# Performance work log

Hardware: AMD Instinct MI355X
Metric: run time of the kernel (lower is better)

The kernel has to match this reference:

```python
"""Hybrid autoregressive decoder trunk with parallel head groups in every layer (Hymba-style).

Each layer: RMSNorm -> one combined input projection whose columns are split among four
causal token-mixer head groups (Conformer conv module, DeepSeek-V3 multi-head latent
attention, multi-scale causal pooling, chunked gMLP spatial gating). Each group's output is
RMSNorm'd, the groups are concatenated and sent through one output projection, then added
to the residual. A pre-normed dense squared-ReLU MLP follows. One final RMSNorm.

Inputs:  x (BATCH, SEQ, D_MODEL) float32, positions (BATCH, SEQ) int32, per-layer weights
         stacked on a leading DEPTH axis.
Output:  (BATCH, SEQ, D_MODEL).
"""
import jax, jax.numpy as jnp
from jax import lax

D_MODEL = 1024
BATCH = 8
SEQ = 4096
DEPTH = 4

N_GROUPS = 4
GROUP_WIDTH = D_MODEL // N_GROUPS
D_MIX = N_GROUPS * GROUP_WIDTH
CONV_KERNEL = 31
MLA_HEADS = 4
MLA_NOPE = 64
MLA_ROPE = 32
MLA_V = GROUP_WIDTH // MLA_HEADS
MLA_Q_RANK = 192
MLA_KV_RANK = 128
ROPE_BASE = 10000.0
ATTN_BLOCK = 128
POOL_WINDOWS = (2, 4, 8, 16)
POOL_CH = GROUP_WIDTH // len(POOL_WINDOWS)
GMLP_HEADS = 4
GMLP_HEAD_DIM = GROUP_WIDTH // GMLP_HEADS
GMLP_CHUNK = 128
D_FF = 4 * D_MODEL
NORM_EPS = 1e-6

D_CONV_IN = 2 * GROUP_WIDTH
D_MLA_IN = MLA_Q_RANK + MLA_KV_RANK + MLA_ROPE
D_POOL_IN = GROUP_WIDTH
D_GMLP_IN = 2 * GROUP_WIDTH
D_IN = D_CONV_IN + D_MLA_IN + D_POOL_IN + D_GMLP_IN


def rms_norm(x, g):
    xf = x.astype(jnp.float32)
    y = xf * lax.rsqrt(jnp.mean(xf * xf, axis=-1, keepdims=True) + NORM_EPS)
    return (y * g.astype(jnp.float32)).astype(x.dtype)


def layer_norm(x, g, b):
    xf = x.astype(jnp.float32)
    mu = jnp.mean(xf, axis=-1, keepdims=True)
    var = jnp.mean(jnp.square(xf - mu), axis=-1, keepdims=True)
    y = (xf - mu) * lax.rsqrt(var + NORM_EPS)
    return (y * g.astype(jnp.float32) + b.astype(jnp.float32)).astype(x.dtype)


def rope_tables(positions):
    inv_freq = ROPE_BASE ** (-jnp.arange(0, MLA_ROPE, 2, dtype=jnp.float32) / MLA_ROPE)
    ang = positions.astype(jnp.float32)[..., None] * inv_freq
    return jnp.cos(ang), jnp.sin(ang)


def apply_rope(x, cos, sin):
    xf = x.astype(jnp.float32)
    x1, x2 = jnp.split(xf, 2, axis=-1)
    return jnp.concatenate([x1 * cos - x2 * sin, x2 * cos + x1 * sin], axis=-1).astype(x.dtype)


def conv_module(z, dw_w, dw_b, ln_g, ln_b, pw_w):
    a, g = jnp.split(z, 2, axis=-1)
    y = a * jax.nn.sigmoid(g)
    y = lax.conv_general_dilated(
        y, dw_w[:, None, :], window_strides=(1,), padding=[(CONV_KERNEL - 1, 0)],
        dimension_numbers=('NWC', 'WIO', 'NWC'), feature_group_count=GROUP_WIDTH) + dw_b
    y = jax.nn.silu(layer_norm(y, ln_g, ln_b))
    return y @ pw_w


def causal_block_attention(q, k, v):
    b, s, h, dk = q.shape
    n_blk = s // ATTN_BLOCK
    scale = dk ** -0.5
    q_blocks = q.reshape(b, n_blk, ATTN_BLOCK, h, dk).transpose(1, 0, 2, 3, 4)
    key_pos = jnp.arange(s)

    def attend(args):
        q_blk, blk = args
        scores = jnp.einsum('bqhd,bkhd->bhqk', q_blk, k).astype(jnp.float32) * scale
        query_pos = blk * ATTN_BLOCK + jnp.arange(ATTN_BLOCK)
        mask = key_pos[None, :] <= query_pos[:, None]
        probs = jax.nn.softmax(jnp.where(mask, scores, -jnp.inf), axis=-1).astype(v.dtype)
        return jnp.einsum('bhqk,bkhd->bqhd', probs, v)

    out = lax.map(attend, (q_blocks, jnp.arange(n_blk)))
    return out.transpose(1, 0, 2, 3, 4).reshape(b, s, h, v.shape[-1])


def latent_attention(z, cos, sin, q_norm_g, w_uq, kv_norm_g, w_ukv):
    b, s, _ = z.shape
    c_q, c_kv, k_rope = jnp.split(z, (MLA_Q_RANK, MLA_Q_RANK + MLA_KV_RANK), axis=-1)
    q = (rms_norm(c_q, q_norm_g) @ w_uq).reshape(b, s, MLA_HEADS, MLA_NOPE + MLA_ROPE)
    kv = (rms_norm(c_kv, kv_norm_g) @ w_ukv).reshape(b, s, MLA_HEADS, MLA_NOPE + MLA_V)
    q_nope, q_rope = jnp.split(q, (MLA_NOPE,), axis=-1)
    k_nope, v = jnp.split(kv, (MLA_NOPE,), axis=-1)
    q_rope = apply_rope(q_rope, cos[:, :, None, :], sin[:, :, None, :])
    k_rope = apply_rope(k_rope, cos, sin)[:, :, None, :]
    q = jnp.concatenate([q_nope, q_rope], axis=-1)
    k = jnp.concatenate([k_nope, jnp.broadcast_to(k_rope, (b, s, MLA_HEADS, MLA_ROPE))], axis=-1)
    return causal_block_attention(q, k, v).reshape(b, s, MLA_HEADS * MLA_V)


def multiscale_pool(z, pool_w, pool_scale):
    b, s, c = z.shape
    zf = z.astype(jnp.float32)
    csum = jnp.concatenate([jnp.zeros((b, 1, c), jnp.float32), jnp.cumsum(zf, axis=1)], axis=1)
    t = jnp.arange(s)
    outs = []
    for g, w in enumerate(POOL_WINDOWS):
        sl = slice(g * POOL_CH, (g + 1) * POOL_CH)
        lo = jnp.maximum(t + 1 - w, 0)
        win_sum = csum[:, 1:, sl] - csum[:, lo, sl]
        count = jnp.minimum(t + 1, w).astype(jnp.float32)
        y = win_sum / count[None, :, None] - zf[..., sl]
        outs.append(jnp.einsum('bsc,cd->bsd', y, pool_w[g].astype(jnp.float32)))
    return (jnp.concatenate(outs, axis=-1) * pool_scale.astype(jnp.float32)).astype(z.dtype)


def spatial_gating(z, norm_g, ws, bs):
    b, s, _ = z.shape
    u, v = jnp.split(z, 2, axis=-1)
    v = rms_norm(v, norm_g).reshape(b, s // GMLP_CHUNK, GMLP_CHUNK, GMLP_HEADS, GMLP_HEAD_DIM)
    causal = jnp.tril(jnp.ones((GMLP_CHUNK, GMLP_CHUNK), dtype=ws.dtype))
    gate = jnp.einsum('hij,bnjhd->bnihd', ws * causal, v) + bs.T[None, None, :, :, None]
    return u * gate.reshape(b, s, GROUP_WIDTH)


def setup_inputs(seed: int = 0) -> dict:
    key = jax.random.key(seed)
    ks = jax.random.split(key, 24)

    def normal(k, shape, scale):
        return jax.random.normal(k, shape, jnp.float32) * scale

    def gain(k, shape):
        return 1.0 + normal(k, shape, 0.05)

    positions = (jnp.arange(SEQ, dtype=jnp.int32)[None, :]
                 + jax.random.randint(ks[1], (BATCH, 1), 0, 1024, dtype=jnp.int32))
    return {
        'x': normal(ks[0], (BATCH, SEQ, D_MODEL), 1.0),
        'positions': positions,
        'mix_norm_g': gain(ks[2], (DEPTH, D_MODEL)),
        'w_in': normal(ks[3], (DEPTH, D_MODEL, D_IN), D_MODEL ** -0.5),
        'conv_dw_w': normal(ks[4], (DEPTH, CONV_KERNEL, GROUP_WIDTH), CONV_KERNEL ** -0.5),
        'conv_dw_b': normal(ks[5], (DEPTH, GROUP_WIDTH), 0.02),
        'conv_ln_g': gain(ks[6], (DEPTH, GROUP_WIDTH)),
        'conv_ln_b': normal(ks[7], (DEPTH, GROUP_WIDTH), 0.02),
        'conv_pw_w': normal(ks[8], (DEPTH, GROUP_WIDTH, GROUP_WIDTH), GROUP_WIDTH ** -0.5),
        'mla_q_norm_g': gain(ks[9], (DEPTH, MLA_Q_RANK)),
        'mla_w_uq': normal(ks[10], (DEPTH, MLA_Q_RANK, MLA_HEADS * (MLA_NOPE + MLA_ROPE)), MLA_Q_RANK ** -0.5),
        'mla_kv_norm_g': gain(ks[11], (DEPTH, MLA_KV_RANK)),
        'mla_w_ukv': normal(ks[12], (DEPTH, MLA_KV_RANK, MLA_HEADS * (MLA_NOPE + MLA_V)), MLA_KV_RANK ** -0.5),
        'pool_w': normal(ks[13], (DEPTH, len(POOL_WINDOWS), POOL_CH, POOL_CH), POOL_CH ** -0.5),
        'pool_scale': gain(ks[14], (DEPTH, GROUP_WIDTH)),
        'gmlp_norm_g': gain(ks[15], (DEPTH, GROUP_WIDTH)),
        'gmlp_ws': normal(ks[16], (DEPTH, GMLP_HEADS, GMLP_CHUNK, GMLP_CHUNK), GMLP_CHUNK ** -0.5),
        'gmlp_bs': 1.0 + normal(ks[17], (DEPTH, GMLP_HEADS, GMLP_CHUNK), 0.1),
        'group_norm_g': gain(ks[18], (DEPTH, N_GROUPS, GROUP_WIDTH)),
        'w_out': normal(ks[19], (DEPTH, D_MIX, D_MODEL), D_MIX ** -0.5),
        'ffn_norm_g': gain(ks[20], (DEPTH, D_MODEL)),
        'w_ff1': normal(ks[21], (DEPTH, D_MODEL, D_FF), D_MODEL ** -0.5),
        'w_ff2': normal(ks[22], (DEPTH, D_FF, D_MODEL), D_FF ** -0.5),
        'final_norm_g': gain(ks[23], (D_MODEL,)),
    }


def reference(x, positions, mix_norm_g, w_in, conv_dw_w, conv_dw_b, conv_ln_g, conv_ln_b, conv_pw_w,
              mla_q_norm_g, mla_w_uq, mla_kv_norm_g, mla_w_ukv, pool_w, pool_scale,
              gmlp_norm_g, gmlp_ws, gmlp_bs, group_norm_g, w_out, ffn_norm_g, w_ff1, w_ff2,
              final_norm_g):
    cos, sin = rope_tables(positions)
    split_at = (D_CONV_IN, D_CONV_IN + D_MLA_IN, D_CONV_IN + D_MLA_IN + D_POOL_IN)
    h = x
    for l in range(DEPTH):
        z = rms_norm(h, mix_norm_g[l]) @ w_in[l]
        z_conv, z_mla, z_pool, z_gmlp = jnp.split(z, split_at, axis=-1)
        o_conv = conv_module(z_conv, conv_dw_w[l], conv_dw_b[l], conv_ln_g[l], conv_ln_b[l], conv_pw_w[l])
        o_mla = latent_attention(z_mla, cos, sin, mla_q_norm_g[l], mla_w_uq[l], mla_kv_norm_g[l], mla_w_ukv[l])
        o_pool = multiscale_pool(z_pool, pool_w[l], pool_scale[l])
        o_gmlp = spatial_gating(z_gmlp, gmlp_norm_g[l], gmlp_ws[l], gmlp_bs[l])
        mixed = jnp.concatenate([rms_norm(o_conv, group_norm_g[l, 0]), rms_norm(o_mla, group_norm_g[l, 1]),
                                 rms_norm(o_pool, group_norm_g[l, 2]), rms_norm(o_gmlp, group_norm_g[l, 3])],
                                axis=-1)
        h = h + mixed @ w_out[l]
        f = jnp.square(jax.nn.relu(rms_norm(h, ffn_norm_g[l]) @ w_ff1[l]))
        h = h + f @ w_ff2[l]
    return rms_norm(h, final_norm_g)
```

## Files before the change

### kernel.hip

```cpp
#include <hip/hip_runtime.h>
#include <hip/hip_cooperative_groups.h>
#include <cstdio>
namespace cg = cooperative_groups;
#ifndef DUP_MASK
#define DUP_MASK 0
#endif
#ifndef MIX_MASK
#define MIX_MASK 15
#endif
#ifndef PH_MASK
#define PH_MASK 127
#endif

#define LAS __attribute__((address_space(3)))
typedef unsigned short bf16_t;
typedef short bf16x8 __attribute__((ext_vector_type(8)));
typedef short bf16x4 __attribute__((ext_vector_type(4)));
typedef float f32x4 __attribute__((ext_vector_type(4)));
typedef float f32x2 __attribute__((ext_vector_type(2)));
typedef float f32x16 __attribute__((ext_vector_type(16)));
typedef unsigned u32x4 __attribute__((ext_vector_type(4)));
typedef unsigned u32x2 __attribute__((ext_vector_type(2)));

constexpr int M_TOK = 32768, DM = 1024, SEQ = 4096, DEPTH = 4;
// ... 72 lines not shown
    static_assert(N == 2 || N == 4 || N == 5 || N == 6 || N == 8 || N == 16, "pin size");
    if constexpr (N == 2) asm volatile("" : "+v"(b[0]), "+v"(b[1]));
    else if constexpr (N == 4) asm volatile("" : "+v"(b[0]), "+v"(b[1]), "+v"(b[2]), "+v"(b[3]));
    else if constexpr (N == 5) asm volatile("" : "+v"(b[0]), "+v"(b[1]), "+v"(b[2]), "+v"(b[3]), "+v"(b[4]));
    else if constexpr (N == 6) asm volatile("" : "+v"(b[0]), "+v"(b[1]), "+v"(b[2]), "+v"(b[3]), "+v"(b[4]), "+v"(b[5]));
    else if constexpr (N == 8) asm volatile("" : "+v"(b[0]), "+v"(b[1]), "+v"(b[2]), "+v"(b[3]), "+v"(b[4]), "+v"(b[5]), "+v"(b[6]), "+v"(b[7]));
    else asm volatile("" : "+v"(b[0]), "+v"(b[1]), "+v"(b[2]), "+v"(b[3]), "+v"(b[4]), "+v"(b[5]), "+v"(b[6]), "+v"(b[7]), "+v"(b[8]), "+v"(b[9]), "+v"(b[10]), "+v"(b[11]), "+v"(b[12]), "+v"(b[13]), "+v"(b[14]), "+v"(b[15]));
}
template <int N> __device__ __forceinline__ void ldfr(u32x4 (&b)[N], const bf16_t* ptr) {
#pragma unroll
    for (int ks = 0; ks < N; ++ks) b[ks] = *(const u32x4*)(ptr + 32 * ks);
}
__device__ __forceinline__ float rsq(float x) { return __builtin_amdgcn_rsqf(x); }


namespace pg8 {
constexpr int BM = 256, BK = 64, HALF = 128, HTB = HALF * BK * 2, STAGE_BYTES = 8 * HTB, NXCD = 8, WGM = 8;
__host__ __device__ __forceinline__ int lds_byte(int r, int c) { const int st = (r >> 4) * 2 + (c >> 5), rr = r & 15, cc = c & 31, ob = rr * 64 + cc * 2; return st * 1024 + (ob ^ (((ob >> 9) & 1) << 5)); }
__host__ __device__ __forceinline__ void stage_rc(int b, int& R, int& C) { const int st = b / 1024, sb = b % 1024, swz = sb ^ (((sb >> 9) & 1) << 5); R = (st >> 1) * 16 + swz / 64; C = (st & 1) * 32 + (swz % 64) / 2; }
__host__ __device__ __forceinline__ int perm32(int rho) { const int n = rho >> 4, i = rho & 15; return 8 * (i >> 2) + 4 * n + (i & 3); }
struct Unit { int pm, pn; };
struct Gemm { const bf16_t* A; const bf16_t* Bt; int M, N, K; };
struct StaticOrder {
    int nM, nN, nwg, G, c;
    __host__ __device__ void init(int M, int N, int G_, int c_) { nM = M / BM; nN = N / BM; nwg = nM * nN; G = G_; c = c_; }
    __host__ __device__ bool next(int i, Unit& u) const {
        const long L = (long)i * G + c; if (L >= nwg) return false;
        int wgid = (int)L; { const int q = nwg / NXCD, r = nwg % NXCD, xcd = wgid % NXCD, off = wgid / NXCD; wgid = (xcd < r ? xcd * (q + 1) : r * (q + 1) + (xcd - r) * q) + off; }
        const int nig = WGM * nN, gid = wgid / nig, fm = gid * WGM, gsz = (nM - fm) < WGM ? (nM - fm) : WGM;
        u.pm = fm + ((wgid % nig) % gsz); u.pn = (wgid % nig) / gsz; return true;
    }
};

struct OrderA {
    StaticOrder base; int c, G;
    __host__ __device__ void init(int M, int G_, int c_) { base.init(M, 6 * BM, G_, c_); c = c_; G = G_; }
    __host__ __device__ bool next(int i, Unit& u) const {
        const int nr = (base.nwg + G - 1) / G;
        if (i < nr) return base.next(i, u);
        const int j = (i - nr) * G + c; if (j >= base.nM) return false;
        u.pm = j; u.pn = 6; return true;
    }
};

__device__ __forceinline__ float row_rs(const float* ssq, int row) {
    const f32x4* p = (const f32x4*)(ssq + (size_t)row * 16);
    const f32x4 a = p[0], b = p[1], c = p[2], d = p[3];
    const float s = ((a[0] + a[1]) + (a[2] + a[3])) + ((b[0] + b[1]) + (b[2] + b[3])) + ((c[0] + c[1]) + (c[2] + c[3])) + ((d[0] + d[1]) + (d[2] + d[3]));
    return 1.0f / sqrtf(s * (1.0f / DM) + EPS);
}
template <int ACT  , bool HALF_LAST_ = false> struct EpiScaleBf16 {
    static constexpr bool PERM = true, HALF_LAST = HALF_LAST_;
    bf16_t* O; int ldc; const LAS float* rstab;
    __device__ __forceinline__ void operator()(const f32x4 (&acc)[2][2][4][2], const Unit& u, int ui, int wr, int wc, int fr, int fq) const {
        const int lrow0 = wr * 64 + fr, row0 = u.pm * BM + lrow0, col0 = u.pn * BM + wc * 32 + 8 * fq;
        float rsv[2][4];
#pragma unroll
        for (int ai = 0; ai < 2; ++ai)
#pragma unroll
            for (int m = 0; m < 4; ++m) rsv[ai][m] = rstab[ui * 256 + lrow0 + ai * HALF + m * 16];
#pragma unroll
        for (int ai = 0; ai < 2; ++ai)
#pragma unroll
            for (int m = 0; m < 4; ++m) {
                const int row = row0 + ai * HALF + m * 16; const float rs = rsv[ai][m];
                bf16_t* rowp = O + (size_t)row * ldc + col0;
#pragma unroll
                for (int bj = 0; bj < 2; ++bj) {
                    if (HALF_LAST && bj == 1 && u.pn == 6) continue;
                    f32x4 v0 = acc[ai][bj][m][0] * rs, v1 = acc[ai][bj][m][1] * rs;
                    if (ACT == 1) {
#pragma unroll
                        for (int j = 0; j < 4; ++j) { const float a = fmaxf(v0[j], 0.f), b = fmaxf(v1[j], 0.f); v0[j] = a * a; v1[j] = b * b; }
                    }
                    u32x4 w; w.x = pk2(v0[0], v0[1]); w.y = pk2(v0[2], v0[3]); w.z = pk2(v1[0], v1[1]); w.w = pk2(v1[2], v1[3]);
                    *(u32x4*)(rowp + bj * HALF) = w;
                }
            }
    }
};
template <class Sched>
__device__ __forceinline__ void build_rs_table(LAS float* rstab, const Sched& S, const float* ssq) {
    int tid = threadIdx.x; asm volatile("" : "+v"(tid));
    Unit u;
#pragma unroll 1
    for (int i0 = 0; i0 < 16; i0 += 8) {
        f32x4 pv[4][4]; bool ok[4];
#pragma unroll
        for (int q = 0; q < 4; ++q) { const int i = i0 + 2 * q + (tid >> 8); ok[q] = S.next(i, u);
            const f32x4* pp = (const f32x4*)(ssq + (size_t)((ok[q] ? u.pm : 0) * BM + (tid & 255)) * 16);
#pragma unroll
            for (int j = 0; j < 4; ++j) pv[q][j] = pp[j]; }
#pragma unroll
        for (int q = 0; q < 4; ++q) { const int i = i0 + 2 * q + (tid >> 8);
            const f32x4 a = pv[q][0], b = pv[q][1], c = pv[q][2], d = pv[q][3];
            const float sm = ((a[0] + a[1]) + (a[2] + a[3])) + ((b[0] + b[1]) + (b[2] + b[3])) + ((c[0] + c[1]) + (c[2] + c[3])) + ((d[0] + d[1]) + (d[2] + d[3]));
            if (ok[q]) rstab[i * 256 + (tid & 255)] = 1.0f / sqrtf(sm * (1.0f / DM) + EPS); }
    }
    __syncthreads();
}
struct EpiResidual {
    static constexpr bool PERM = true, HALF_LAST = false;
    bf16_t* hb; float* ssq;
    __device__ __forceinline__ void operator()(const f32x4 (&acc)[2][2][4][2], const Unit& u, int  , int wr, int wc, int fr, int fq) const {
        const int row0 = u.pm * BM + wr * 64 + fr, col0 = u.pn * BM + wc * 32 + 8 * fq;
        u32x4 rv[2][2];
#pragma unroll
        for (int bj = 0; bj < 2; ++bj) rv[0][bj] = *(const u32x4*)(hb + (size_t)row0 * DM + col0 + bj * HALF);
#pragma unroll
        for (int g = 0; g < 8; ++g) {
            const int ai = g >> 2, m = g & 3;
            const int row = row0 + ai * HALF + m * 16; const size_t off = (size_t)row * DM + col0; float s = 0.f;
            if (g < 7) { const int g1 = g + 1; const size_t off1 = (size_t)(row0 + (g1 >> 2) * HALF + (g1 & 3) * 16) * DM + col0;
#pragma unroll
                for (int bj = 0; bj < 2; ++bj) rv[g1 & 1][bj] = *(const u32x4*)(hb + off1 + bj * HALF); }
#pragma unroll
            for (int bj = 0; bj < 2; ++bj) {
                const u32x4 r = rv[g & 1][bj]; const f32x4 a0 = acc[ai][bj][m][0], a1 = acc[ai][bj][m][1];
                u32x4 o; o.x = pk2(bf_lo(r.x) + a0[0], bf_hi(r.x) + a0[1]); o.y = pk2(bf_lo(r.y) + a0[2], bf_hi(r.y) + a0[3]);
                o.z = pk2(bf_lo(r.z) + a1[0], bf_hi(r.z) + a1[1]); o.w = pk2(bf_lo(r.w) + a1[2], bf_hi(r.w) + a1[3]);
                *(u32x4*)(hb + off + bj * HALF) = o;
#pragma unroll
                for (int e = 0; e < 4; ++e) { const float x0 = bf_lo(o[e]), x1 = bf_hi(o[e]); s += x0 * x0 + x1 * x1; }
            }
            s += __shfl_xor(s, 16); s += __shfl_xor(s, 32);
            if (fq == 0) ssq[(size_t)row * 16 + u.pn * 4 + wc] = s;
        }
    }
};

template <class Epi, class Sched>
__device__ __forceinline__ void gemm_phase(LAS unsigned char* lds, const Gemm g, const Sched& S, const Epi& E) {
    int tid = threadIdx.x; asm volatile("" : "+v"(tid));
    const int wid = __builtin_amdgcn_readfirstlane(tid >> 6), lane = tid & 63, wr = wid >> 2, wc = wid & 3, fr = lane & 15, fq = lane >> 4;
    const int K = g.K, nt = K / BK;
    unsigned voffA[2], voffB[2];
#pragma unroll
    for (int i = 0; i < 2; ++i) { int R, C; stage_rc(tid * 16 + i * 8192, R, C); const int Rb = Epi::PERM ? ((R & ~31) + perm32(R & 31)) : R;
        voffA[i] = (unsigned)(R * K + C) * 2u; voffB[i] = (unsigned)(Rb * K + C) * 2u; }
    const size_t kstep = (size_t)(BK * 2);
    const size_t hstep = (size_t)HALF * K * 2;
    const size_t tstep = 2 * hstep;
    const unsigned ldsw = (unsigned)wid * 1024u;
    const int aoff = lds_byte(wr * 64 + fr, fq * 8), boff = lds_byte(wc * 32 + fr, fq * 8);
#define PG8_SA(b, h) (((b) * 2 + (h)) * HTB)
#define PG8_SB(b, h) ((4 + (b) * 2 + (h)) * HTB)
#define PG8_STAGE(bufoff, gbase, voff) do { _Pragma("unroll") for (int _i = 0; _i < 2; ++_i) \
        __builtin_amdgcn_global_load_lds((const unsigned*)((const char*)(gbase) + (voff)[_i]), (LAS unsigned*)(lds + (bufoff) + ldsw + _i * 8192), 16, 0, 0); } while (0)
#define PG8_LDA(dst, b, h) do { _Pragma("unroll") for (int m = 0; m < 4; ++m) _Pragma("unroll") for (int k = 0; k < 2; ++k) dst[m][k] = *(const LAS bf16x8*)(lds + PG8_SA(b, h) + aoff + m * 2048 + k * 1024); } while (0)
#define PG8_LDB(dst, b, h) do { _Pragma("unroll") for (int n = 0; n < 2; ++n) _Pragma("unroll") for (int k = 0; k < 2; ++k) dst[n][k] = *(const LAS bf16x8*)(lds + PG8_SB(b, h) + boff + n * 2048 + k * 1024); } while (0)
#define PG8_MMA(ai, bj, At, Bt) do { __builtin_amdgcn_s_setprio(1); _Pragma("unroll") for (int m = 0; m < 4; ++m) _Pragma("unroll") for (int n = 0; n < 2; ++n) _Pragma("unroll") for (int k = 0; k < 2; ++k) \
        acc[ai][bj][m][n] = __builtin_amdgcn_mfma_f32_16x16x32_bf16(Bt[n][k], At[m][k], acc[ai][bj][m][n], 0, 0, 0); __builtin_amdgcn_s_setprio(0); } while (0)
#define PG8_WAIT_V(n) asm volatile("s_waitcnt vmcnt(" #n ")" ::: "memory")
#define PG8_WAIT_L(n) asm volatile("s_waitcnt lgkmcnt(" #n ")" ::: "memory")
#define PG8_BAR __builtin_amdgcn_s_barrier()
#define PG8_SCHED __builtin_amdgcn_sched_barrier(0)
#define PG8_IFFULL(x) do { if constexpr (Epi::HALF_LAST) { if (!halfu) { x; } } else { x; } } while (0)
    Unit cur, nxt; int ui = 0;
    if (!S.next(0, cur)) return;
    f32x4 acc[2][2][4][2];
#pragma unroll
    for (int a = 0; a < 2; ++a)
#pragma unroll
        for (int b = 0; b < 2; ++b)
#pragma unroll
            for (int m = 0; m < 4; ++m)
#pragma unroll
                for (int n = 0; n < 2; ++n) acc[a][b][m][n] = (f32x4){0.f, 0.f, 0.f, 0.f};
    bf16x8 At[4][2], B0[2][2], B1[2][2];
    const char* cA = (const char*)g.A + (size_t)cur.pm * tstep; const char* cB = (const char*)g.Bt + (size_t)cur.pn * tstep;
    PG8_STAGE(PG8_SB(0, 0), cB, voffB); PG8_STAGE(PG8_SA(0, 0), cA, voffA); PG8_STAGE(PG8_SB(0, 1), cB + hstep, voffB); PG8_STAGE(PG8_SA(0, 1), cA + hstep, voffA);
    if (wr == 1) PG8_BAR;
    PG8_WAIT_V(4); PG8_BAR;
    PG8_STAGE(PG8_SB(1, 0), cB + kstep, voffB); PG8_STAGE(PG8_SA(1, 0), cA + kstep, voffA); PG8_STAGE(PG8_SB(1, 1), cB + hstep + kstep, voffB);
    PG8_WAIT_V(6); PG8_BAR;
    for (;;) {
        const bool has_next = S.next(ui + 1, nxt);
        const bool halfu = Epi::HALF_LAST && cur.pn == 6; (void)halfu;
        const char* nA = has_next ? (const char*)g.A + (size_t)nxt.pm * tstep : cA; const char* nB = has_next ? (const char*)g.Bt + (size_t)nxt.pn * tstep : cB;
        for (int t = 0; t < nt; t += 2) {
            const bool last = (t == nt - 2);
            const char* a1 = cA + (size_t)(t + 1) * kstep;
            const char* a2 = last ? nA : cA + (size_t)(t + 2) * kstep; const char* b2 = last ? nB : cB + (size_t)(t + 2) * kstep;
            const char* a3 = a2 + kstep; const char* b3 = b2 + kstep;
            PG8_LDB(B0, 0, 0); PG8_SCHED; PG8_LDA(At, 0, 0); PG8_STAGE(PG8_SA(1, 1), a1 + hstep, voffA);
            PG8_WAIT_L(8); PG8_BAR; PG8_WAIT_L(0); PG8_MMA(0, 0, At, B0); PG8_BAR; PG8_SCHED;
            PG8_IFFULL(PG8_LDB(B1, 0, 1)); PG8_STAGE(PG8_SB(0, 0), b2, voffB);
            PG8_BAR; PG8_WAIT_L(0); PG8_IFFULL(PG8_MMA(0, 1, At, B1)); PG8_BAR;
            PG8_LDA(At, 0, 1); PG8_STAGE(PG8_SA(0, 0), a2, voffA);
            PG8_BAR; PG8_WAIT_L(0); PG8_MMA(1, 0, At, B0); PG8_BAR; PG8_SCHED;
            PG8_STAGE(PG8_SB(0, 1), b2 + hstep, voffB);
            PG8_WAIT_V(6); PG8_BAR; PG8_IFFULL(PG8_MMA(1, 1, At, B1)); PG8_BAR;
            PG8_LDB(B0, 1, 0); PG8_SCHED; PG8_LDA(At, 1, 0); PG8_STAGE(PG8_SA(0, 1), a2 + hstep, voffA);
            PG8_WAIT_L(8); PG8_BAR; PG8_WAIT_L(0); PG8_MMA(0, 0, At, B0); PG8_BAR; PG8_SCHED;
            PG8_IFFULL(PG8_LDB(B1, 1, 1)); PG8_STAGE(PG8_SB(1, 0), b3, voffB);
            PG8_BAR; PG8_WAIT_L(0); PG8_IFFULL(PG8_MMA(0, 1, At, B1)); PG8_BAR;
            PG8_LDA(At, 1, 1); PG8_STAGE(PG8_SA(1, 0), a3, voffA);
            PG8_BAR; PG8_WAIT_L(0); PG8_MMA(1, 0, At, B0); PG8_BAR; PG8_SCHED;
            PG8_STAGE(PG8_SB(1, 1), b3 + hstep, voffB);
            PG8_WAIT_V(6); PG8_BAR; PG8_IFFULL(PG8_MMA(1, 1, At, B1)); PG8_BAR;
        }
        E(acc, cur, ui, wr, wc, fr, fq);
        if (!has_next) break;
#pragma unroll
        for (int a = 0; a < 2; ++a)
#pragma unroll
            for (int b = 0; b < 2; ++b)
#pragma unroll
                for (int m = 0; m < 4; ++m)
#pragma unroll
                    for (int n = 0; n < 2; ++n) acc[a][b][m][n] = (f32x4){0.f, 0.f, 0.f, 0.f};
        cur = nxt; cA = nA; cB = nB; ++ui;
    }
    PG8_WAIT_V(0);
    if (wr == 0) PG8_BAR;
    PG8_BAR;
#undef PG8_SA
#undef PG8_SB
#undef PG8_STAGE
#undef PG8_LDA
#undef PG8_LDB
#undef PG8_MMA
#undef PG8_WAIT_V
#undef PG8_WAIT_L
#undef PG8_BAR
#undef PG8_SCHED
#undef PG8_IFFULL
}
}

__device__ __forceinline__ void pinf8(float (&v)[32], int o) {
    asm volatile("" : "+v"(v[o]), "+v"(v[o + 1]), "+v"(v[o + 2]), "+v"(v[o + 3]), "+v"(v[o + 4]), "+v"(v[o + 5]), "+v"(v[o + 6]), "+v"(v[o + 7]));
}
__device__ __forceinline__ void transpose_item(const float* W, int N, const float* kscale, const float* nscale, bf16_t* WT, int ldk, LAS float* scr, int item, int lane) {
    const int nblk = N / 32, kb = item / nblk, nb = item % nblk, k0 = 64 * kb, n0 = 32 * nb;
    const int c = lane & 7;
    float v[32];
    const float* src = W + (size_t)(k0 + (lane >> 5)) * N + n0 + (lane & 31);
#pragma unroll
    for (int i = 0; i < 32; ++i) v[i] = src[(size_t)(2 * i) * N];
    f32x4 ks0 = (f32x4){1.f, 1.f, 1.f, 1.f}, ks1 = ks0;
    if (kscale) { ks0 = *(const f32x4*)(kscale + k0 + 8 * c); ks1 = *(const f32x4*)(kscale + k0 + 8 * c + 4); }
    float nsv[4];
#pragma unroll
    for (int j = 0; j < 4; ++j) nsv[j] = nscale ? nscale[n0 + (lane >> 3) + 8 * j] : 1.0f;
    pinf8(v, 0); pinf8(v, 8); pinf8(v, 16); pinf8(v, 24);
#pragma unroll
    for (int i = 0; i < 32; ++i) scr[(2 * i + (lane >> 5)) * 33 + (lane & 31)] = v[i];
    asm volatile("s_waitcnt lgkmcnt(0)" ::: "memory");
#pragma unroll
    for (int j = 0; j < 4; ++j) { const int n = (lane >> 3) + 8 * j; const LAS float* s = scr + (8 * c) * 33 + n; const float ns = nsv[j];
        u32x4 o; o.x = pk2(s[0 * 33] * ks0[0] * ns, s[1 * 33] * ks0[1] * ns); o.y = pk2(s[2 * 33] * ks0[2] * ns, s[3 * 33] * ks0[3] * ns);
        o.z = pk2(s[4 * 33] * ks1[0] * ns, s[5 * 33] * ks1[1] * ns); o.w = pk2(s[6 * 33] * ks1[2] * ns, s[7 * 33] * ks1[3] * ns);
        *(u32x4*)(WT + (size_t)(n0 + n) * ldk + k0 + 8 * c) = o; }
    asm volatile("s_waitcnt lgkmcnt(0)" ::: "memory");
}

__device__ __forceinline__ void phase_prologue(KP p, LAS unsigned char* lds) {
    int tid = threadIdx.x; asm volatile("" : "+v"(tid));
    const int lane = tid & 63, wave = tid >> 6;
// ... 214 lines not shown
    {
        f32x4 acc[8][3];
        wgemm<6, 3>(acc, CQ + fr * CQLD + 8 * fq, CQLD, (const bf16_t*)(ws + OFF_UQ + l * SZ_UQ) + (size_t)(48 * w + fr) * 192 + 8 * fq, 192);
        const int head = (3 * w) / 6, d0 = 16 * ((3 * w) % 6);
        u32x4 csn[16];
        if (w & 1) {
#pragma unroll
            for (int mt = 0; mt < 8; ++mt) { const float* rt = (const float*)(ws + OFF_ROPE) + (size_t)(c0 + 16 * mt + fr) * 32 + 4 * fq; csn[2 * mt] = *(const u32x4*)rt; csn[2 * mt + 1] = *(const u32x4*)(rt + 16); }
            pin(csn);
        }
#pragma unroll
        for (int mt = 0; mt < 8; ++mt) {
            const float rs = RSQ[16 * mt + fr];
            f32x4 a0 = acc[mt][0] * rs, a1 = acc[mt][1] * rs, a2 = acc[mt][2] * rs;
            if (w & 1) { const f32x4 cs = __builtin_bit_cast(f32x4, csn[2 * mt]), sn = __builtin_bit_cast(f32x4, csn[2 * mt + 1]); const f32x4 x1 = a1, x2 = a2; a1 = x1 * cs - x2 * sn; a2 = x2 * cs + x1 * sn; }
            bf16_t* qd = (bf16_t*)(ws + OFF_Q) + ((size_t)(bidx * 4 + head) * SEQ + s0 + 16 * mt + fr) * 96 + d0 + 4 * fq;
            u32x2 o; o.x = pk2(a0[0], a0[1]); o.y = pk2(a0[2], a0[3]); *(u32x2*)(qd) = o;
            o.x = pk2(a1[0], a1[1]); o.y = pk2(a1[2], a1[3]); *(u32x2*)(qd + 16) = o;
            o.x = pk2(a2[0], a2[1]); o.y = pk2(a2[2], a2[3]); *(u32x2*)(qd + 32) = o;
        }
    }
#pragma unroll 1
    for (int pz = 0; pz < 2; ++pz) {
        f32x4 acc[8][2];
        wgemm<4, 2>(acc, CK + fr * CKLD + 8 * fq, CKLD, (const bf16_t*)(ws + OFF_UKV + l * SZ_UKV) + (size_t)(64 * w + 32 * pz + fr) * 128 + 8 * fq, 128);
        const int head = w >> 1;
#pragma unroll
        for (int mt = 0; mt < 8; ++mt) {
            const float rs = RSK[16 * mt + fr]; const int spos = s0 + 16 * mt + fr;
#pragma unroll
            for (int n = 0; n < 2; ++n) {
                const f32x4 a = acc[mt][n] * rs; const unsigned p0 = pk2(a[0], a[1]), p1 = pk2(a[2], a[3]);
                if ((w & 1) == 0) { u32x2 o; o.x = p0; o.y = p1; *(u32x2*)((bf16_t*)(ws + OFF_K) + ((size_t)(bidx * 4 + head) * SEQ + spos) * 96 + 16 * (2 * pz + n) + 4 * fq) = o; }
                else { bf16_t* vv = (bf16_t*)(ws + OFF_VT) + ((size_t)(bidx * 4 + head) * 64 + 16 * (2 * pz + n) + 4 * fq) * SEQ + spos;
                    vv[0] = (bf16_t)(p0 & 0xffff); vv[SEQ] = (bf16_t)(p0 >> 16); vv[2 * SEQ] = (bf16_t)(p1 & 0xffff); vv[3 * SEQ] = (bf16_t)(p1 >> 16); }
            }
        }
    }
    __syncthreads();
    {
        u32x4 zv[9];
#pragma unroll
        for (int i = 0; i < 9; ++i) { int q = tid + 512 * i; q = q < 143 * 32 ? q : 143 * 32 - 1; const int r = q >> 5, pc = q & 31; const int rr = (s0 - 15 + r >= 0) ? (c0 - 15 + r) : c0;
            zv[i] = *(const u32x4*)(zb + (size_t)rr * DIN_P + ZC_POOL + 8 * pc); }
        { u32x4 (&z8)[8] = *(u32x4 (*)[8])&zv[0]; pin(z8); }
#pragma unroll
        for (int i = 0; i < 9; ++i) { const int q = tid + 512 * i; if (q < 143 * 32) *(LAS u32x4*)(ZP + (q >> 5) * YLD + 8 * (q & 31)) = zv[i]; }
    }
    __syncthreads();
#pragma unroll
    for (int i = 0; i < 8; ++i) {
        const int g = i & 3, W = 2 << g, idx = tid + 512 * (i >> 2), r = idx >> 3, pc = 8 * g + (idx & 7);
        const int spos = s0 + r; const int cnt = (spos + 1) < W ? (spos + 1) : W; const float inv = 1.0f / (float)cnt;
        const LAS bf16_t* zp = ZP + (r + 15) * YLD + 8 * pc;
        float sum[8];
#pragma unroll
        for (int e = 0; e < 8; ++e) sum[e] = 0.f;
        const u32x4 self = *(const LAS u32x4*)zp;
#pragma unroll
        for (int j = 0; j < W; ++j) { const u32x4 v = *(const LAS u32x4*)(zp - j * YLD); const float m = j < cnt ? 1.f : 0.f;
#pragma unroll
            for (int e = 0; e < 4; ++e) { sum[2 * e] += m * bf_lo(v[e]); sum[2 * e + 1] += m * bf_hi(v[e]); } }
        u32x4 yv;
#pragma unroll
        for (int e = 0; e < 4; ++e) yv[e] = pk2(sum[2 * e] * inv - bf_lo(self[e]), sum[2 * e + 1] * inv - bf_hi(self[e]));
        *(LAS u32x4*)(YP + r * YLD + 8 * pc) = yv;
    }
// ... 93 lines not shown
    for (int i = 0; i < 3; ++i) { const int q = tid + 512 * i; rk[i] = *(const u32x4*)(Kg + (size_t)(q / 12) * 96 + 8 * (q % 12)); }
#pragma unroll
    for (int i = 0; i < 2; ++i) { const int q = tid + 512 * i; rv[i] = *(const u32x4*)(Vg + (size_t)(q >> 4) * SEQ + 8 * (q & 15)); }
    for (int st = 0; st < nst; ++st) {
        LAS bf16_t* ksm0 = (LAS bf16_t*)(lds + (st & 1) * KV_BUF); LAS bf16_t* vsm0 = (LAS bf16_t*)(lds + (st & 1) * KV_BUF + KS_BYTES);
#pragma unroll
        for (int i = 0; i < 3; ++i) { const int q = tid + 512 * i; *(LAS u32x4*)(ksm0 + (q / 12) * KLD + 8 * (q % 12)) = rk[i]; }
#pragma unroll
        for (int i = 0; i < 2; ++i) { const int q = tid + 512 * i; *(LAS u32x4*)(vsm0 + (q >> 4) * VSLD + 8 * (q & 15)) = rv[i]; }
        if (st + 1 < nst) {
            const int k1 = 128 * (st + 1);
#pragma unroll
            for (int i = 0; i < 3; ++i) { const int q = tid + 512 * i; rk[i] = *(const u32x4*)(Kg + (size_t)(k1 + q / 12) * 96 + 8 * (q % 12)); }
#pragma unroll
            for (int i = 0; i < 2; ++i) { const int q = tid + 512 * i; rv[i] = *(const u32x4*)(Vg + (size_t)(q >> 4) * SEQ + k1 + 8 * (q & 15)); }
        }
        __syncthreads();
#pragma unroll
        for (int sub = 0; sub < 2; ++sub) {
        const int kt = 2 * st + sub;
        const LAS bf16_t* ksm = ksm0 + 64 * sub * KLD; const LAS bf16_t* vsm = vsm0 + 64 * sub;
        if (64 * kt <= wave_q0 + 31) {
            f32x16 s0, s1;
#pragma unroll
            for (int i = 0; i < 16; ++i) { s0[i] = 0.f; s1[i] = 0.f; }
            u32x4 ka[6], kb[6];
#pragma unroll
            for (int ks = 0; ks < 6; ++ks) { ka[ks] = *(const LAS u32x4*)(ksm + lr * KLD + 16 * ks + 8 * lh); kb[ks] = *(const LAS u32x4*)(ksm + (32 + lr) * KLD + 16 * ks + 8 * lh); }
            pin(ka); pin(kb);
#pragma unroll
            for (int ks = 0; ks < 6; ++ks) { s0 = mfma32(as_bf16x8(ka[ks]), qf[ks], s0); s1 = mfma32(as_bf16x8(kb[ks]), qf[ks], s1); }
            u32x4 va[4], vb[4];
#pragma unroll
            for (int q = 0; q < 4; ++q) { const LAS bf16_t* vp = vsm + lr * VSLD + 16 * q + 4 * lh;
                const u32x2 lo = *(const LAS u32x2*)(vp), hi = *(const LAS u32x2*)(vp + 8); va[q] = (u32x4){lo.x, lo.y, hi.x, hi.y};
                const u32x2 lo2 = *(const LAS u32x2*)(vp + 32 * VSLD), hi2 = *(const LAS u32x2*)(vp + 32 * VSLD + 8); vb[q] = (u32x4){lo2.x, lo2.y, hi2.x, hi2.y}; }
            if (64 * kt + 63 > wave_q0) {
#pragma unroll
                for (int i = 0; i < 16; ++i) { const int key = 64 * kt + (i & 3) + 8 * (i >> 2) + 4 * lh;
                    if (key > qrow) s0[i] = -1e30f; if (key + 32 > qrow) s1[i] = -1e30f; }
            }
            float mx = s0[0];
#pragma unroll
            for (int i = 1; i < 16; ++i) mx = fmaxf(mx, s0[i]);
#pragma unroll
            for (int i = 0; i < 16; ++i) mx = fmaxf(mx, s1[i]);
            mx = fmaxf(mx, __shfl_xor(mx, 32));
            if (__builtin_amdgcn_ballot_w64(mx > mrun) != 0ull) {
                const float mnew = fmaxf(mrun, mx), alpha = fast_exp2(mrun - mnew);
                lrun *= alpha; mrun = mnew; o0 = o0 * alpha; o1 = o1 * alpha;
            }
            float rsum = 0.f;
#pragma unroll
            for (int i = 0; i < 16; ++i) { s0[i] = fast_exp2(s0[i] - mrun); s1[i] = fast_exp2(s1[i] - mrun); rsum += s0[i] + s1[i]; }
            lrun += rsum;
            pin(va); pin(vb);
#pragma unroll
            for (int q = 0; q < 4; ++q) {
                u32x4 pw;
#pragma unroll
                for (int e = 0; e < 4; ++e) pw[e] = (q >> 1) == 0 ? pk2(s0[8 * (q & 1) + 2 * e], s0[8 * (q & 1) + 2 * e + 1]) : pk2(s1[8 * (q & 1) + 2 * e], s1[8 * (q & 1) + 2 * e + 1]);
                const bf16x8 pf = as_bf16x8(pw);
                o0 = mfma32(as_bf16x8(va[q]), pf, o0); o1 = mfma32(as_bf16x8(vb[q]), pf, o1);
            }
        }
        }
    }
    const float ltot = lrun + __shfl_xor(lrun, 32), inv = fast_rcp(ltot);
    o0 = o0 * inv; o1 = o1 * inv;
// ... 54 lines not shown
#endif
 continue; }
        if (ph == 1 + 7 * DEPTH) {
            const float* ssq = (const float*)(ws + OFF_SSQA);
            for (int r4 = gw; r4 < M_TOK / 4; r4 += NGW) {
                u32x4 xv[8];
#pragma unroll
                for (int q = 0; q < 4; ++q)
#pragma unroll
                    for (int j = 0; j < 2; ++j) xv[2 * q + j] = *((const u32x4*)((const bf16_t*)(ws + OFF_HB) + (size_t)(4 * r4 + q) * DM) + lane + 64 * j);
                float sp = ssq[(size_t)(4 * r4) * 16 + lane];
                pin(xv);
                sp += __shfl_xor(sp, 1); sp += __shfl_xor(sp, 2); sp += __shfl_xor(sp, 4); sp += __shfl_xor(sp, 8);
                const float rsl = rsq(sp * (1.0f / DM) + EPS);
#pragma unroll
                for (int q = 0; q < 4; ++q) {
                    const float rs = __shfl(rsl, 16 * q);
#pragma unroll
                    for (int j = 0; j < 2; ++j) {
                        const f32x4* gg = (const f32x4*)(p->final_norm_g + 512 * j + 8 * lane); const f32x4 g0 = gg[0], g1 = gg[1]; const u32x4 v = xv[2 * q + j];
                        f32x4* orow = (f32x4*)(p->out + (size_t)(4 * r4 + q) * DM + 512 * j + 8 * lane);
                        orow[0] = (f32x4){bf_lo(v.x) * rs * g0[0], bf_hi(v.x) * rs * g0[1], bf_lo(v.y) * rs * g0[2], bf_hi(v.y) * rs * g0[3]};
                        orow[1] = (f32x4){bf_lo(v.z) * rs * g1[0], bf_hi(v.z) * rs * g1[1], bf_lo(v.w) * rs * g1[2], bf_hi(v.w) * rs * g1[3]};
                    }
                }
            }
            continue;
        }
        const int l = (ph - 1) / 7, sub = (ph - 1) % 7;
        pg8::StaticOrder S;
#if PH_MASK & 2
        if (sub == 0) {
            pg8::Gemm g{(const bf16_t*)(ws + OFF_HB), (const bf16_t*)(ws + OFF_WIN + l * SZ_WIN), M_TOK, DIN_P, DM};
            pg8::OrderA SA; SA.init(M_TOK, gridDim.x, blockIdx.x);
            LAS float* rstab = (LAS float*)(lds + pg8::STAGE_BYTES);
            pg8::build_rs_table(rstab, SA, (const float*)(ws + OFF_SSQA));
            pg8::EpiScaleBf16<0, true> E{(bf16_t*)(ws + OFF_ZB), DIN_P, rstab};
            pg8::gemm_phase(lds, g, SA, E);
        } else
#endif
#if PH_MASK & 4
        if (sub == 1) {
            for (int ch = blockIdx.x; ch < M_TOK / 128; ch += gridDim.x) mixer_chunk(p, lds, l, ch);
        } else
#endif
#if PH_MASK & 8
        if (sub == 2) {
            for (int it0 = blockIdx.x; it0 < 256; it0 += gridDim.x) { const int it = (it0 & 7) * 32 + (it0 >> 3);
                const int bh = it >> 3, pr = it & 7; attn_block(p, lds, bh, 256 * pr); attn_block(p, lds, bh, 256 * (15 - pr)); }
        } else
#endif
        if (sub == 3) {
            const float* sm = (const float*)(ws + OFF_SSQM); bf16_t* mixed = (bf16_t*)(ws + OFF_MIX);
            for (int r8 = gw; r8 < M_TOK / 8; r8 += NGW) {
                u32x4 mv[4]; f32x4 s4[4];
#pragma unroll
                for (int q = 0; q < 4; ++q) { const int row = 8 * r8 + 2 * q + (lane >> 5); s4[q] = *(const f32x4*)(sm + (size_t)row * 4); mv[q] = *(const u32x4*)(mixed + (size_t)row * DM + 256 + 8 * (lane & 31)); }
                pin(mv);
#pragma unroll
                for (int q = 0; q < 4; ++q) { const int row = 8 * r8 + 2 * q + (lane >> 5);
                    const float rs = rsq(((s4[q][0] + s4[q][1]) + (s4[q][2] + s4[q][3])) * (1.0f / 256.0f) + EPS); u32x4 v = mv[q];
#pragma unroll
                    for (int e = 0; e < 4; ++e) v[e] = pk2(bf_lo(v[e]) * rs, bf_hi(v[e]) * rs);
                    *(u32x4*)(mixed + (size_t)row * DM + 256 + 8 * (lane & 31)) = v; }
            }
        } else
#if PH_MASK & 16
        if (sub == 4) {
            pg8::Gemm g{(const bf16_t*)(ws + OFF_MIX), (const bf16_t*)(ws + OFF_WOUT + l * SZ_WOUT), M_TOK, DM, DM};
            S.init(M_TOK, DM, gridDim.x, blockIdx.x);
            pg8::EpiResidual E{(bf16_t*)(ws + OFF_HB), (float*)(ws + OFF_SSQF)};
// ... 60 lines not shown
```

Measured before the change: 4.204 ms.

## Drop half-tile GEMM scheduling and permute V-transpose layout for 128-bit LDS reads

Removes the OrderA schedule that handled the final column tile as a half-width unit. The input-projection GEMM now uses the plain static tile order over the full padded width, which adds some redundant MMA work on the padding but gives a simpler, uniform pipeline. The V-transpose store permutes sequence positions inside each 16-row group. This lets the attention kernel load each V fragment with one 128-bit LDS read instead of two 64-bit reads. The layout change is only correct if the permutation matches the fragment order the MFMA expects.

```diff
diff --git a/kernel.hip b/kernel.hip
--- a/kernel.hip
+++ b/kernel.hip
@@ -128,25 +128,14 @@
     }
 };
 
-struct OrderA {
-    StaticOrder base; int c, G;
-    __host__ __device__ void init(int M, int G_, int c_) { base.init(M, 6 * BM, G_, c_); c = c_; G = G_; }
-    __host__ __device__ bool next(int i, Unit& u) const {
-        const int nr = (base.nwg + G - 1) / G;
-        if (i < nr) return base.next(i, u);
-        const int j = (i - nr) * G + c; if (j >= base.nM) return false;
-        u.pm = j; u.pn = 6; return true;
-    }
-};
-
 __device__ __forceinline__ float row_rs(const float* ssq, int row) {
     const f32x4* p = (const f32x4*)(ssq + (size_t)row * 16);
     const f32x4 a = p[0], b = p[1], c = p[2], d = p[3];
     const float s = ((a[0] + a[1]) + (a[2] + a[3])) + ((b[0] + b[1]) + (b[2] + b[3])) + ((c[0] + c[1]) + (c[2] + c[3])) + ((d[0] + d[1]) + (d[2] + d[3]));
     return 1.0f / sqrtf(s * (1.0f / DM) + EPS);
 }
-template <int ACT  , bool HALF_LAST_ = false> struct EpiScaleBf16 {
-    static constexpr bool PERM = true, HALF_LAST = HALF_LAST_;
+template <int ACT  > struct EpiScaleBf16 {
+    static constexpr bool PERM = true;
     bf16_t* O; int ldc; const LAS float* rstab;
     __device__ __forceinline__ void operator()(const f32x4 (&acc)[2][2][4][2], const Unit& u, int ui, int wr, int wc, int fr, int fq) const {
         const int lrow0 = wr * 64 + fr, row0 = u.pm * BM + lrow0, col0 = u.pn * BM + wc * 32 + 8 * fq;
@@ -163,7 +152,6 @@
                 bf16_t* rowp = O + (size_t)row * ldc + col0;
 #pragma unroll
                 for (int bj = 0; bj < 2; ++bj) {
-                    if (HALF_LAST && bj == 1 && u.pn == 6) continue;
                     f32x4 v0 = acc[ai][bj][m][0] * rs, v1 = acc[ai][bj][m][1] * rs;
                     if (ACT == 1) {
 #pragma unroll
@@ -175,8 +163,7 @@
             }
     }
 };
-template <class Sched>
-__device__ __forceinline__ void build_rs_table(LAS float* rstab, const Sched& S, const float* ssq) {
+__device__ __forceinline__ void build_rs_table(LAS float* rstab, const StaticOrder& S, const float* ssq) {
     int tid = threadIdx.x; asm volatile("" : "+v"(tid));
     Unit u;
 #pragma unroll 1
@@ -196,7 +183,7 @@
     __syncthreads();
 }
 struct EpiResidual {
-    static constexpr bool PERM = true, HALF_LAST = false;
+    static constexpr bool PERM = true;
     bf16_t* hb; float* ssq;
     __device__ __forceinline__ void operator()(const f32x4 (&acc)[2][2][4][2], const Unit& u, int  , int wr, int wc, int fr, int fq) const {
         const int row0 = u.pm * BM + wr * 64 + fr, col0 = u.pn * BM + wc * 32 + 8 * fq;
@@ -225,8 +212,8 @@
     }
 };
 
-template <class Epi, class Sched>
-__device__ __forceinline__ void gemm_phase(LAS unsigned char* lds, const Gemm g, const Sched& S, const Epi& E) {
+template <class Epi>
+__device__ __forceinline__ void gemm_phase(LAS unsigned char* lds, const Gemm g, const StaticOrder& S, const Epi& E) {
     int tid = threadIdx.x; asm volatile("" : "+v"(tid));
     const int wid = __builtin_amdgcn_readfirstlane(tid >> 6), lane = tid & 63, wr = wid >> 2, wc = wid & 3, fr = lane & 15, fq = lane >> 4;
     const int K = g.K, nt = K / BK;
@@ -251,7 +238,6 @@
 #define PG8_WAIT_L(n) asm volatile("s_waitcnt lgkmcnt(" #n ")" ::: "memory")
 #define PG8_BAR __builtin_amdgcn_s_barrier()
 #define PG8_SCHED __builtin_amdgcn_sched_barrier(0)
-#define PG8_IFFULL(x) do { if constexpr (Epi::HALF_LAST) { if (!halfu) { x; } } else { x; } } while (0)
     Unit cur, nxt; int ui = 0;
     if (!S.next(0, cur)) return;
     f32x4 acc[2][2][4][2];
@@ -272,7 +258,6 @@
     PG8_WAIT_V(6); PG8_BAR;
     for (;;) {
         const bool has_next = S.next(ui + 1, nxt);
-        const bool halfu = Epi::HALF_LAST && cur.pn == 6; (void)halfu;
         const char* nA = has_next ? (const char*)g.A + (size_t)nxt.pm * tstep : cA; const char* nB = has_next ? (const char*)g.Bt + (size_t)nxt.pn * tstep : cB;
         for (int t = 0; t < nt; t += 2) {
             const bool last = (t == nt - 2);
@@ -281,20 +266,20 @@
             const char* a3 = a2 + kstep; const char* b3 = b2 + kstep;
             PG8_LDB(B0, 0, 0); PG8_SCHED; PG8_LDA(At, 0, 0); PG8_STAGE(PG8_SA(1, 1), a1 + hstep, voffA);
             PG8_WAIT_L(8); PG8_BAR; PG8_WAIT_L(0); PG8_MMA(0, 0, At, B0); PG8_BAR; PG8_SCHED;
-            PG8_IFFULL(PG8_LDB(B1, 0, 1)); PG8_STAGE(PG8_SB(0, 0), b2, voffB);
-            PG8_BAR; PG8_WAIT_L(0); PG8_IFFULL(PG8_MMA(0, 1, At, B1)); PG8_BAR;
+            PG8_LDB(B1, 0, 1); PG8_STAGE(PG8_SB(0, 0), b2, voffB);
+            PG8_BAR; PG8_WAIT_L(0); PG8_MMA(0, 1, At, B1); PG8_BAR;
             PG8_LDA(At, 0, 1); PG8_STAGE(PG8_SA(0, 0), a2, voffA);
             PG8_BAR; PG8_WAIT_L(0); PG8_MMA(1, 0, At, B0); PG8_BAR; PG8_SCHED;
             PG8_STAGE(PG8_SB(0, 1), b2 + hstep, voffB);
-            PG8_WAIT_V(6); PG8_BAR; PG8_IFFULL(PG8_MMA(1, 1, At, B1)); PG8_BAR;
+            PG8_WAIT_V(6); PG8_BAR; PG8_MMA(1, 1, At, B1); PG8_BAR;
             PG8_LDB(B0, 1, 0); PG8_SCHED; PG8_LDA(At, 1, 0); PG8_STAGE(PG8_SA(0, 1), a2 + hstep, voffA);
             PG8_WAIT_L(8); PG8_BAR; PG8_WAIT_L(0); PG8_MMA(0, 0, At, B0); PG8_BAR; PG8_SCHED;
-            PG8_IFFULL(PG8_LDB(B1, 1, 1)); PG8_STAGE(PG8_SB(1, 0), b3, voffB);
-            PG8_BAR; PG8_WAIT_L(0); PG8_IFFULL(PG8_MMA(0, 1, At, B1)); PG8_BAR;
+            PG8_LDB(B1, 1, 1); PG8_STAGE(PG8_SB(1, 0), b3, voffB);
+            PG8_BAR; PG8_WAIT_L(0); PG8_MMA(0, 1, At, B1); PG8_BAR;
             PG8_LDA(At, 1, 1); PG8_STAGE(PG8_SA(1, 0), a3, voffA);
             PG8_BAR; PG8_WAIT_L(0); PG8_MMA(1, 0, At, B0); PG8_BAR; PG8_SCHED;
             PG8_STAGE(PG8_SB(1, 1), b3 + hstep, voffB);
-            PG8_WAIT_V(6); PG8_BAR; PG8_IFFULL(PG8_MMA(1, 1, At, B1)); PG8_BAR;
+            PG8_WAIT_V(6); PG8_BAR; PG8_MMA(1, 1, At, B1); PG8_BAR;
         }
         E(acc, cur, ui, wr, wc, fr, fq);
         if (!has_next) break;
@@ -321,7 +306,6 @@
 #undef PG8_WAIT_L
 #undef PG8_BAR
 #undef PG8_SCHED
-#undef PG8_IFFULL
 }
 }
 
@@ -602,7 +586,8 @@
             for (int n = 0; n < 2; ++n) {
                 const f32x4 a = acc[mt][n] * rs; const unsigned p0 = pk2(a[0], a[1]), p1 = pk2(a[2], a[3]);
                 if ((w & 1) == 0) { u32x2 o; o.x = p0; o.y = p1; *(u32x2*)((bf16_t*)(ws + OFF_K) + ((size_t)(bidx * 4 + head) * SEQ + spos) * 96 + 16 * (2 * pz + n) + 4 * fq) = o; }
-                else { bf16_t* vv = (bf16_t*)(ws + OFF_VT) + ((size_t)(bidx * 4 + head) * 64 + 16 * (2 * pz + n) + 4 * fq) * SEQ + spos;
+                else { const int fp = ((fr & 4) << 1) | ((fr & 8) >> 1) | (fr & 3);
+                    bf16_t* vv = (bf16_t*)(ws + OFF_VT) + ((size_t)(bidx * 4 + head) * 64 + 16 * (2 * pz + n) + 4 * fq) * SEQ + (spos - fr + fp);
                     vv[0] = (bf16_t)(p0 & 0xffff); vv[SEQ] = (bf16_t)(p0 >> 16); vv[2 * SEQ] = (bf16_t)(p1 & 0xffff); vv[3 * SEQ] = (bf16_t)(p1 >> 16); }
             }
         }
@@ -762,9 +747,7 @@
             for (int ks = 0; ks < 6; ++ks) { s0 = mfma32(as_bf16x8(ka[ks]), qf[ks], s0); s1 = mfma32(as_bf16x8(kb[ks]), qf[ks], s1); }
             u32x4 va[4], vb[4];
 #pragma unroll
-            for (int q = 0; q < 4; ++q) { const LAS bf16_t* vp = vsm + lr * VSLD + 16 * q + 4 * lh;
-                const u32x2 lo = *(const LAS u32x2*)(vp), hi = *(const LAS u32x2*)(vp + 8); va[q] = (u32x4){lo.x, lo.y, hi.x, hi.y};
-                const u32x2 lo2 = *(const LAS u32x2*)(vp + 32 * VSLD), hi2 = *(const LAS u32x2*)(vp + 32 * VSLD + 8); vb[q] = (u32x4){lo2.x, lo2.y, hi2.x, hi2.y}; }
+            for (int q = 0; q < 4; ++q) { const LAS bf16_t* vp = vsm + lr * VSLD + 16 * q + 8 * lh; va[q] = *(const LAS u32x4*)vp; vb[q] = *(const LAS u32x4*)(vp + 32 * VSLD); }
             if (64 * kt + 63 > wave_q0) {
 #pragma unroll
                 for (int i = 0; i < 16; ++i) { const int key = 64 * kt + (i & 3) + 8 * (i >> 2) + 4 * lh;
@@ -885,11 +868,11 @@
 #if PH_MASK & 2
         if (sub == 0) {
             pg8::Gemm g{(const bf16_t*)(ws + OFF_HB), (const bf16_t*)(ws + OFF_WIN + l * SZ_WIN), M_TOK, DIN_P, DM};
-            pg8::OrderA SA; SA.init(M_TOK, gridDim.x, blockIdx.x);
+            S.init(M_TOK, DIN_P, gridDim.x, blockIdx.x);
             LAS float* rstab = (LAS float*)(lds + pg8::STAGE_BYTES);
-            pg8::build_rs_table(rstab, SA, (const float*)(ws + OFF_SSQA));
-            pg8::EpiScaleBf16<0, true> E{(bf16_t*)(ws + OFF_ZB), DIN_P, rstab};
-            pg8::gemm_phase(lds, g, SA, E);
+            pg8::build_rs_table(rstab, S, (const float*)(ws + OFF_SSQA));
+            pg8::EpiScaleBf16<0> E{(bf16_t*)(ws + OFF_ZB), DIN_P, rstab};
+            pg8::gemm_phase(lds, g, S, E);
         } else
 #endif
 #if PH_MASK & 4
```

After: 4.198 ms. About the same (-0.1%).
